# Kernel optimization log

Measured on AMD Instinct MI355X. Metric: run time of the kernel, lower is better.

Reference implementation:

```python
"""Hybrid bidirectional encoder trunk (DEPTH post-norm DeepNorm layers) applied to two request batches with shared weights.

Each layer:
  h = x @ w_in  -> [q | k | v | fnet channels | gate logits]   (one combined input projection)
  branch A: differential attention (8 heads, two softmax maps per head, A1 - lambda*A2, T5 relative bias shared by all layers)
  branch B: FNet mixing on 8 channel groups: Re(2-D DFT over (positions, group channels))
  each branch projected to D_MODEL, merged by per-channel sigmoid gates, one output projection
  x = LN(alpha*x + mixer(x));  x = LN(alpha*x + SwiGLU(x))
Inputs: x_prompt (BATCH, SEQ, D_MODEL), x_sample (DEC_BATCH, DEC_SEQ, D_MODEL) + weights.
Outputs: (y_prompt (BATCH, SEQ, D_MODEL), y_sample (DEC_BATCH, DEC_SEQ, D_MODEL)).
"""
import math
import jax, jax.numpy as jnp
from jax import lax

D_MODEL = 2048
BATCH = 16
SEQ = 2048
DEPTH = 2
DEC_BATCH = 4
DEC_SEQ = 8192

N_HEADS = 8
HEAD_DIM = 128
V_DIM = 2 * HEAD_DIM
QK_WIDTH = N_HEADS * 2 * HEAD_DIM
ATTN_WIDTH = N_HEADS * V_DIM
Q_BLOCK = 128
N_FGROUPS = 8
FGROUP_DIM = 128
FNET_WIDTH = N_FGROUPS * FGROUP_DIM
IN_WIDTH = 2 * QK_WIDTH + ATTN_WIDTH + FNET_WIDTH + 2 * D_MODEL
D_FF = ((8 * D_MODEL + 3 * 256 - 1) // (3 * 256)) * 256
N_BUCKETS = 32
MAX_DISTANCE = 128
ALPHA = (2.0 * DEPTH) ** 0.25
BETA = (8.0 * DEPTH) ** -0.25
LN_EPS = 1e-5


def _layernorm(x, g, b):
    xf = x.astype(jnp.float32)
    mu = jnp.mean(xf, axis=-1, keepdims=True)
    var = jnp.mean(jnp.square(xf - mu), axis=-1, keepdims=True)
    return ((xf - mu) * lax.rsqrt(var + LN_EPS) * g.astype(jnp.float32) + b.astype(jnp.float32)).astype(x.dtype)


def _rel_bucket(rel):
    """T5 bidirectional bucket of relative position rel = key_pos - query_pos (int32)."""
    nb = N_BUCKETS // 2
    ret = jnp.where(rel > 0, nb, 0)
    n = jnp.abs(rel)
    max_exact = nb // 2
    nf = jnp.maximum(n, 1).astype(jnp.float32)
    large = max_exact + (jnp.log(nf / max_exact) / math.log(MAX_DISTANCE / max_exact) * (nb - max_exact)).astype(jnp.int32)
    large = jnp.minimum(large, nb - 1)
    return ret + jnp.where(n < max_exact, n, large)


def _diff_attention(q, k, v, lam, rel_bias, lam_init):
    """q, k: (B, S, H, 2, d); v: (B, S, H, 2d). Returns (B, S, H, 2d)."""
    B, S = q.shape[0], q.shape[1]
    nblk = S // Q_BLOCK
    k1 = k[..., 0, :]
    k2 = k[..., 1, :]
    qb = (q * (HEAD_DIM ** -0.5)).reshape(B, nblk, Q_BLOCK, N_HEADS, 2, HEAD_DIM).transpose(1, 0, 3, 2, 4, 5)
    starts = jnp.arange(nblk, dtype=jnp.int32) * Q_BLOCK
    k_pos = jnp.arange(S, dtype=jnp.int32)
    lamf = lam.astype(jnp.float32)
    lam_full = jnp.exp(jnp.sum(lamf[0] * lamf[1])) - jnp.exp(jnp.sum(lamf[2] * lamf[3])) + lam_init

    def block(args):
        qblk, start = args
        q_pos = start + jnp.arange(Q_BLOCK, dtype=jnp.int32)
        bias = rel_bias[_rel_bucket(k_pos[None, :] - q_pos[:, None])]
        bias = bias.transpose(2, 0, 1).astype(jnp.float32)[None]
        s1 = jnp.einsum('bhqd,bshd->bhqs', qblk[..., 0, :], k1).astype(jnp.float32) + bias
        s2 = jnp.einsum('bhqd,bshd->bhqs', qblk[..., 1, :], k2).astype(jnp.float32) + bias
        a = jax.nn.softmax(s1, axis=-1) - lam_full * jax.nn.softmax(s2, axis=-1)
        return jnp.einsum('bhqs,bshd->bqhd', a.astype(v.dtype), v)

    o = lax.map(block, (qb, starts))
    return o.transpose(1, 0, 2, 3, 4).reshape(B, S, N_HEADS, V_DIM)


def _fourier_mix(f):
    """f: (B, S, FNET_WIDTH). Real part of orthonormal 2-D DFT over (positions, channels of each group)."""
    B, S = f.shape[0], f.shape[1]
    fg = f.reshape(B, S, N_FGROUPS, FGROUP_DIM).astype(jnp.float32)
    y = jnp.fft.fft2(fg, axes=(1, 3), norm="ortho").real
    return y.reshape(B, S, FNET_WIDTH).astype(f.dtype)


def _layer(x, l, rel_bias, w_in, b_gate, lam, subln_g, w_br_attn, w_br_fnet, w_out,
           ln1_g, ln1_b, w_gu, w_down, ln2_g, ln2_b):
    B, S = x.shape[0], x.shape[1]
    lam_init = 0.8 - 0.6 * math.exp(-0.3 * l)
    h = x @ w_in[l]
    o0 = QK_WIDTH
    o1 = o0 + QK_WIDTH
    o2 = o1 + ATTN_WIDTH
    o3 = o2 + FNET_WIDTH
    q = h[..., :o0].reshape(B, S, N_HEADS, 2, HEAD_DIM)
    k = h[..., o0:o1].reshape(B, S, N_HEADS, 2, HEAD_DIM)
    v = h[..., o1:o2].reshape(B, S, N_HEADS, V_DIM)
    f = h[..., o2:o3]
    g = h[..., o3:] + b_gate[l]

    o = _diff_attention(q, k, v, lam[l], rel_bias, lam_init)
    of = o.astype(jnp.float32)
    of = of * lax.rsqrt(jnp.mean(jnp.square(of), axis=-1, keepdims=True) + LN_EPS)
    o = (of * subln_g[l].astype(jnp.float32) * (1.0 - lam_init)).astype(x.dtype)
    y_attn = o.reshape(B, S, ATTN_WIDTH) @ w_br_attn[l]

    y_fnet = _fourier_mix(f) @ w_br_fnet[l]

    gates = jax.nn.sigmoid(g)
    merged = gates[..., :D_MODEL] * y_attn + gates[..., D_MODEL:] * y_fnet
    x = _layernorm(ALPHA * x + merged @ w_out[l], ln1_g[l], ln1_b[l])

    gu = x @ w_gu[l]
    y_ffn = (jax.nn.silu(gu[..., :D_FF]) * gu[..., D_FF:]) @ w_down[l]
    return _layernorm(ALPHA * x + y_ffn, ln2_g[l], ln2_b[l])


def _trunk(x, rel_bias, ln_in_g, ln_in_b, w_in, b_gate, lam, subln_g, w_br_attn, w_br_fnet,
           w_out, ln1_g, ln1_b, w_gu, w_down, ln2_g, ln2_b):
    x = _layernorm(x, ln_in_g, ln_in_b)
    for l in range(DEPTH):
        x = _layer(x, l, rel_bias, w_in, b_gate, lam, subln_g, w_br_attn, w_br_fnet, w_out,
                   ln1_g, ln1_b, w_gu, w_down, ln2_g, ln2_b)
    return x


def setup_inputs(seed: int = 0) -> dict:
    key = jax.random.key(seed)
    ks = jax.random.split(key, 20)
    f32 = jnp.float32

    def nrm(k, shape, scale):
        return jax.random.normal(k, shape, f32) * scale

    return {
        "x_prompt": nrm(ks[0], (BATCH, SEQ, D_MODEL), 1.0),
        "x_sample": nrm(ks[1], (DEC_BATCH, DEC_SEQ, D_MODEL), 1.0),
        "rel_bias": nrm(ks[2], (N_BUCKETS, N_HEADS), 0.5),
        "ln_in_g": 1.0 + nrm(ks[3], (D_MODEL,), 0.02),
        "ln_in_b": nrm(ks[4], (D_MODEL,), 0.02),
        "w_in": nrm(ks[5], (DEPTH, D_MODEL, IN_WIDTH), D_MODEL ** -0.5),
        "b_gate": nrm(ks[6], (DEPTH, 2 * D_MODEL), 0.02),
        "lam": nrm(ks[7], (DEPTH, 4, HEAD_DIM), 0.1),
        "subln_g": 1.0 + nrm(ks[8], (DEPTH, V_DIM), 0.02),
        "w_br_attn": nrm(ks[9], (DEPTH, ATTN_WIDTH, D_MODEL), ATTN_WIDTH ** -0.5),
        "w_br_fnet": nrm(ks[10], (DEPTH, FNET_WIDTH, D_MODEL), FNET_WIDTH ** -0.5),
        "w_out": nrm(ks[11], (DEPTH, D_MODEL, D_MODEL), BETA * D_MODEL ** -0.5),
        "ln1_g": 1.0 + nrm(ks[12], (DEPTH, D_MODEL), 0.02),
        "ln1_b": nrm(ks[13], (DEPTH, D_MODEL), 0.02),
        "w_gu": nrm(ks[14], (DEPTH, D_MODEL, 2 * D_FF), D_MODEL ** -0.5),
        "w_down": nrm(ks[15], (DEPTH, D_FF, D_MODEL), BETA * D_FF ** -0.5),
        "ln2_g": 1.0 + nrm(ks[16], (DEPTH, D_MODEL), 0.02),
        "ln2_b": nrm(ks[17], (DEPTH, D_MODEL), 0.02),
    }


def reference(x_prompt, x_sample, rel_bias, ln_in_g, ln_in_b, w_in, b_gate, lam, subln_g,
              w_br_attn, w_br_fnet, w_out, ln1_g, ln1_b, w_gu, w_down, ln2_g, ln2_b):
    y_prompt = _trunk(x_prompt, rel_bias, ln_in_g, ln_in_b, w_in, b_gate, lam, subln_g,
                      w_br_attn, w_br_fnet, w_out, ln1_g, ln1_b, w_gu, w_down, ln2_g, ln2_b)
    y_sample = _trunk(x_sample, rel_bias, ln_in_g, ln_in_b, w_in, b_gate, lam, subln_g,
                      w_br_attn, w_br_fnet, w_out, ln1_g, ln1_b, w_gu, w_down, ln2_g, ln2_b)
    return (y_prompt, y_sample)
```

## Files before the change

kernel.hip:

```cpp
#include <hip/hip_runtime.h>
#include <hip/hip_bf16.h>
#include <cstdio>
#include <cstdint>

#ifndef MK_PER_PHASE
#define MK_PER_PHASE 0
#endif

namespace pg8 {
#define PG8_LAS __attribute__((address_space(3)))
typedef unsigned short bf16_t;
typedef short bf16x8 __attribute__((ext_vector_type(8)));
typedef float f32x4 __attribute__((ext_vector_type(4)));
typedef unsigned u32x4 __attribute__((ext_vector_type(4)));
constexpr int BM = 256, BK = 64, HALF = 128, HTB = HALF * BK * 2, STAGE_BYTES = 8 * HTB, NXCD = 8, WGM = 4;

__host__ __device__ __forceinline__ int lds_byte(int r, int c) { const int st = (r >> 4) * 2 + (c >> 5), rr = r & 15, cc = c & 31, ob = rr * 64 + cc * 2; return st * 1024 + (ob ^ (((ob >> 9) & 1) << 5)); }
__host__ __device__ __forceinline__ void stage_rc(int b, int& R, int& C) { const int st = b / 1024, sb = b % 1024, swz = sb ^ (((sb >> 9) & 1) << 5); R = (st >> 1) * 16 + swz / 64; C = (st & 1) * 32 + (swz % 64) / 2; }
__host__ __device__ __forceinline__ int perm32(int rho) { const int n = rho >> 4, i = rho & 15; return 8 * (i >> 2) + 4 * n + (i & 3); }

struct Unit { int pm, pn; };

struct StaticOrder {
    int nM, nN, nwg, G, c;
// ... 11 lines not shown
    __device__ __forceinline__ const char* abase(const Unit& u) const { return A + (long)u.pm * aUnit; }
    __device__ __forceinline__ const char* bbase(const Unit& u) const { return B + (long)u.pn * bUnit + (long)u.pm * bPm; }
};
__device__ __forceinline__ ProbLin make_lin(const bf16_t* A, int lda, const bf16_t* B, int ldb, int K) {
    ProbLin p; p.A = (const char*)A; p.B = (const char*)B; p.aUnit = (long)BM * lda * 2; p.bUnit = (long)BM * ldb * 2; p.bPm = 0; p.rsA = (unsigned)lda; p.rsB = (unsigned)ldb;
    p.hsA = (long)HALF * lda * 2; p.hsB = (long)HALF * ldb * 2; p.K = K; return p;
}
struct ProbF0 {
    const char* A; const char* B; int lgN2; int K;
    unsigned rsA, rsB; long hsA, hsB;
    __device__ __forceinline__ const char* abase(const Unit& u) const { return A + (long)u.pm * (256L * 2048 * 2); }
    __device__ __forceinline__ const char* bbase(const Unit& u) const { const int bs = 2 * u.pn, b = bs >> lgN2, s2 = bs & ((1 << lgN2) - 1); return B + ((long)b * (128L << lgN2) + s2) * 4096L; }
};

typedef float f32x2_t_ __attribute__((ext_vector_type(2))); typedef __bf16 bf16x2_t_ __attribute__((ext_vector_type(2)));
__device__ __forceinline__ unsigned cvt_pk_bf16(float lo, float hi) { const f32x2_t_ v = {lo, hi}; return __builtin_bit_cast(unsigned, __builtin_convertvector(v, bf16x2_t_)); }
__device__ __forceinline__ float bf_lo(unsigned w) { return __uint_as_float(w << 16); }
__device__ __forceinline__ float bf_hi(unsigned w) { return __uint_as_float(w & 0xffff0000u); }
__device__ __forceinline__ float sigmoidf_(float x) { return __builtin_amdgcn_rcpf(1.0f + __expf(-x)); }

#define PG8_PACK8(v0, v1) ((u32x4){cvt_pk_bf16((v0)[0], (v0)[1]), cvt_pk_bf16((v0)[2], (v0)[3]), cvt_pk_bf16((v1)[0], (v1)[1]), cvt_pk_bf16((v1)[2], (v1)[3])})

struct EpiInProj {
    static constexpr bool PERM = true;
    bf16_t* qkv; bf16_t* gate; const float* bgate;
    __device__ __forceinline__ void operator()(const f32x4 (&acc)[2][2][4][2], const Unit& u, int wr, int wc, int fr, int fq) const {
        const int row0 = u.pm * BM + wr * 64 + fr; const bool isg = u.pn >= 24;
        const int colt = isg ? (u.pn - 24) * BM : u.pn * BM; bf16_t* base = isg ? gate : qkv; const int ldc = isg ? 4096 : 6144;
        const int col0 = colt + wc * 32 + 8 * fq;
        f32x4 bv[2][2];
#pragma unroll
        for (int bj = 0; bj < 2; ++bj)
#pragma unroll
            for (int n = 0; n < 2; ++n) bv[bj][n] = isg ? *(const f32x4*)(bgate + col0 + bj * HALF + 4 * n) * -1.4426950408889634f : (f32x4){0.f, 0.f, 0.f, 0.f};
#pragma unroll
        for (int ai = 0; ai < 2; ++ai)
#pragma unroll
            for (int m = 0; m < 4; ++m) { bf16_t* rowp = base + (size_t)(row0 + ai * HALF + m * 16) * ldc + col0;
#pragma unroll
                for (int bj = 0; bj < 2; ++bj) { f32x4 v0 = acc[ai][bj][m][0] + bv[bj][0], v1 = acc[ai][bj][m][1] + bv[bj][1];
                    if (isg) {
#pragma unroll
                        for (int e = 0; e < 4; ++e) { v0[e] = __builtin_amdgcn_rcpf(1.0f + __builtin_amdgcn_exp2f(v0[e])); v1[e] = __builtin_amdgcn_rcpf(1.0f + __builtin_amdgcn_exp2f(v1[e])); } }
                    *(u32x4*)(rowp + bj * HALF) = PG8_PACK8(v0, v1); } }
    }
};
struct EpiF0 {
    static constexpr bool PERM = true;
    bf16_t* Zt; int lgN2;
    __device__ __forceinline__ void operator()(const f32x4 (&acc)[2][2][4][2], const Unit& u, int wr, int wc, int fr, int fq) const {
#pragma unroll
        for (int bj = 0; bj < 2; ++bj) { const int bs = 2 * u.pn + bj, b = bs >> lgN2, s2 = bs & ((1 << lgN2) - 1);
#pragma unroll
            for (int ai = 0; ai < 2; ++ai)
#pragma unroll
                for (int m = 0; m < 4; ++m) { const int r = u.pm * BM + ai * HALF + wr * 64 + m * 16 + fr;
                    int part, g, c;
                    if (r < 520) { part = 0; g = r / 65; c = r - g * 65; } else { const int q = r - 520; part = 1; g = q / 63; c = q - g * 63 + 1; }
                    const u32x4 v = PG8_PACK8(acc[ai][bj][m][0], acc[ai][bj][m][1]);
                    const size_t a0 = (((((size_t)(b * 1024 + g * 128 + c)) << lgN2) + s2) * 2 + part) * 128 + wc * 32 + 8 * fq;
                    *(u32x4*)(Zt + a0) = v;
                    if (c != 0 && c != 64) { const size_t a1 = (((((size_t)(b * 1024 + g * 128 + 128 - c)) << lgN2) + s2) * 2 + part) * 128 + wc * 32 + 8 * fq;
                        const unsigned sg = part ? 0x80008000u : 0u; *(u32x4*)(Zt + a1) = (u32x4){v[0] ^ sg, v[1] ^ sg, v[2] ^ sg, v[3] ^ sg}; }
                    else *(u32x4*)(Zt + a0 + 128) = (u32x4){0u, 0u, 0u, 0u}; } }
    }
};
struct EpiF1 {
    static constexpr bool PERM = true;
    bf16_t* G2; int lgN2;
    __device__ __forceinline__ void operator()(const f32x4 (&acc)[2][2][4][2], const Unit& u, int wr, int wc, int fr, int fq) const {
#pragma unroll
        for (int bj = 0; bj < 2; ++bj) { const int n = u.pn * BM + bj * HALF + wc * 32 + 8 * fq, bc = n >> lgN2, s2 = n & ((1 << lgN2) - 1);
#pragma unroll
            for (int ai = 0; ai < 2; ++ai)
#pragma unroll
                for (int m = 0; m < 4; ++m) { const int k1 = wr * 64 + m * 16 + fr;
// ... 256 lines not shown
  float cb;
  if (dj <= -159) cb = cL;
  else if (dj >= 159) cb = cR;
  else { cb = 0.f; const int ib = dj - r32 + 4 * hi + 128;
#pragma unroll
    for (int r = 0; r < 16; ++r) { const int i0 = ib + (r & 3) + 8 * (r >> 2); p[r] += tab[min(max(i0, 0), 256)]; } }
  float pmax = p[0];
#pragma unroll
  for (int r = 1; r < 16; ++r) pmax = fmaxf(pmax, p[r]);
  { auto rr = __builtin_amdgcn_permlane32_swap(__float_as_uint(pmax), __float_as_uint(pmax), false, false);
    pmax = fmaxf(__uint_as_float(rr[0]), __uint_as_float(rr[1])) + cb; }
  float mn, alpha;
  if (__builtin_expect(__all(pmax - m_reg <= THR / SCALE), 1)) { mn = m_reg; alpha = 1.f; }
  else { mn = fmaxf(m_reg, pmax); alpha = __builtin_amdgcn_exp2f((m_reg - mn) * C); m_reg = mn;
    if (hi == 0) al_l[r32] = alpha; asm volatile("s_waitcnt lgkmcnt(0)" ::: "memory");
#pragma unroll
    for (int d = 0; d < 8; ++d)
#pragma unroll
      for (int r = 0; r < 16; ++r) o[d][r] *= al_l[crow(r, hi)]; }
  const float mnC = (cb - mn) * C;
  float ps = 0;
#pragma unroll
  for (int r = 0; r < 16; ++r) { p[r] = __builtin_amdgcn_exp2f(fmaf(p[r], C, mnC)); ps += p[r]; }
  { auto rr = __builtin_amdgcn_permlane32_swap(__float_as_uint(ps), __float_as_uint(ps), false, false);
    ps = __uint_as_float(rr[0]) + __uint_as_float(rr[1]); }
  l_reg = l_reg * alpha + ps;
#define PK4(P, BASE, OUT) do { unsigned a0 = cvtpk(P[BASE + 0], P[BASE + 1]), a1 = cvtpk(P[BASE + 2], P[BASE + 3]);   \
    unsigned b0 = cvtpk(P[BASE + 4], P[BASE + 5]), b1 = cvtpk(P[BASE + 6], P[BASE + 7]);                              \
    auto r0 = __builtin_amdgcn_permlane32_swap(a0, b0, false, false); auto r1 = __builtin_amdgcn_permlane32_swap(a1, b1, false, false); \
    u32x4 w = {r0[0], r1[0], r0[1], r1[1]}; OUT = *reinterpret_cast<bf16x8*>(&w); } while (0)
  PK4(p, 0, pa0); PK4(p, 8, pa1);
#undef PK4
}
template <int S, class Hook, class Dma> __device__ __forceinline__ void sub_step(f32x16 (&o)[8], ldsc_t k0, ldsc_t k1, ldsc_t k2, ldsc_t k3, int kd, ldsc_t vb, const bf16x8* qr, float& m_reg, float& l_reg, float* al_l,
                                                           int r32, int hi, int dj, const float* tab, float cL, float cR, const Hook& hook, const Dma& dma) {
  f32x16 p; bf16x8 pa0, pa1;
  qk_sub(p, k0 + S * 8192, k1 + S * 8192, k2 + S * 8192, k3 + S * 8192, kd, qr, hook);
  VG g0 = vload<0, S>(vb), g1 = vload<1, S>(vb);
  softmax_sub(p, m_reg, l_reg, pa0, pa1, o, al_l, r32, hi, dj, tab, cL, cR);
  SBAR(); __builtin_amdgcn_s_setprio(1);
  vmma(o[0], g0, pa0, pa1); dma(0); SBAR(); g0 = vload<2, S>(vb); SBAR();
  vmma(o[1], g1, pa0, pa1); dma(1); SBAR(); g1 = vload<3, S>(vb); SBAR();
  vmma(o[2], g0, pa0, pa1); dma(2); SBAR(); g0 = vload<4, S>(vb); SBAR();
  vmma(o[3], g1, pa0, pa1); dma(3); SBAR(); g1 = vload<5, S>(vb); SBAR();
  vmma(o[4], g0, pa0, pa1); SBAR(); g0 = vload<6, S>(vb); SBAR();
  vmma(o[5], g1, pa0, pa1); SBAR(); g1 = vload<7, S>(vb); SBAR();
  vmma(o[6], g0, pa0, pa1); SBAR(); vmma(o[7], g1, pa0, pa1); __builtin_amdgcn_s_setprio(0); SBAR();
}

__device__ __forceinline__ void attn_unit(const bf16* __restrict__ qkvb, int seq, int q0, int h, ldsp_t ldsb, float* wsc, const float* tab, float lam) {
  int tid_ = threadIdx.x; asm volatile("" : "+v"(tid_));
  const int tid = tid_, wid = __builtin_amdgcn_readfirstlane(tid >> 6), lane = tid & 63, r32 = lane & 31, hi = lane >> 5, mapw = wid >> 2, rg = wid & 3;
  float* ws = wsc + wid * 64; float* li_l = ws; float* al_l = ws + 32;
  float m_reg = -1e30f, l_reg = 0; bf16x8 qr[8]; f32x16 o[8];
#pragma unroll
  for (int d = 0; d < 8; ++d) o[d] = f32x16{};
  const int q0w = q0 + rg * 32;
  const bf16* Qw = qkvb + (long)(q0w + r32) * LD + h * 256 + mapw * 128 + hi * 8;
#pragma unroll
  for (int d0 = 0; d0 < 8; ++d0) qr[d0] = *reinterpret_cast<const bf16x8*>(Qw + d0 * 16);
  unsigned koff0, voff0;
  { const int row = 4 * wid + (lane >> 4), c = (lane & 15) ^ (row & 15); koff0 = (unsigned)(row * LD + 2048 + h * 256 + c * 8) * 2u; }
  { const int subt = 2 * wid + (lane >> 5), kk = ((subt >> 3) << 3) | ((lane & 31) >> 2), key = (kk & ~0xC) | ((kk & 4) << 1) | ((kk & 8) >> 1), col = (subt & 7) * 32 + 8 * (lane & 3);
    voff0 = (unsigned)(key * LD + 4096 + h * 256 + col) * 2u; }
  const char* kvb = (const char*)qkvb;
  const long tstep = 64L * LD * 2;
#define DMA_K1(g_, b, i_) __builtin_amdgcn_global_load_lds((const unsigned*)((g_) + (((i_) & 1) * 32 * LD * 2 + ((i_) >> 1) * 256) + koff0), (__attribute__((address_space(3))) unsigned*)(ldsb + (b) * STAGE + (wid + 8 * (i_)) * 1024), 16, 0, 0)
#define DMA_V1(g_, b, i_) __builtin_amdgcn_global_load_lds((const unsigned*)((g_) + ((i_) * 16 * LD * 2) + voff0), (__attribute__((address_space(3))) unsigned*)(ldsb + (b) * STAGE + V_OFF + (wid + 8 * (i_)) * 1024), 16, 0, 0)
  const int NT = seq / 64;
  const float cL = __int_as_float(__builtin_amdgcn_readfirstlane(__float_as_int(tab[0]))), cR = __int_as_float(__builtin_amdgcn_readfirstlane(__float_as_int(tab[256])));
  ldsc_t kp[4];
#pragma unroll
  for (int d = 0; d < 4; ++d) kp[d] = (ldsc_t)ldsb + (mapw * 16384 + r32 * 256 + ((d * 32 + hi * 16) ^ ((r32 & 15) << 4)));
  const int kd = (r32 & 8) ? -128 : 128;
  const ldsc_t vp = (ldsc_t)ldsb + (V_OFF + v_rd_base(lane));
  { _Pragma("unroll") for (int i = 0; i < 4; ++i) { DMA_K1(kvb, 0, i); DMA_V1(kvb, 0, i); } }
  asm volatile("s_waitcnt vmcnt(0)" : "+v"(qr[0]), "+v"(qr[1]), "+v"(qr[2]), "+v"(qr[3]), "+v"(qr[4]), "+v"(qr[5]), "+v"(qr[6]), "+v"(qr[7]) :: "memory");
  for (int j = 0; j < NT; ++j) {
    const int bo = (j & 1) * STAGE; const int bn = (j + 1) & 1; const bool more = j + 1 < NT;
    const char* gn = kvb + (long)(j + 1) * tstep;
    asm volatile("s_waitcnt vmcnt(0)" ::: "memory");
    asm volatile("" ::: "memory"); __builtin_amdgcn_s_barrier(); asm volatile("" ::: "memory");
    sub_step<0>(o, kp[0] + bo, kp[1] + bo, kp[2] + bo, kp[3] + bo, kd, vp + bo, qr, m_reg, l_reg, al_l, r32, hi, 64 * j - q0w, tab, cL, cR, [&](int i) { if (more) DMA_K1(gn, bn, i); }, [&](int i) { if (more) DMA_V1(gn, bn, i); });
    sub_step<1>(o, kp[0] + bo, kp[1] + bo, kp[2] + bo, kp[3] + bo, kd, vp + bo, qr, m_reg, l_reg, al_l, r32, hi, 64 * j + 32 - q0w, tab, cL, cR, [](int) {}, [](int) {});
  }
  if (hi == 0) li_l[r32] = l_reg; asm volatile("s_waitcnt lgkmcnt(0)" ::: "memory");
  float rli[16];
#pragma unroll
  for (int r = 0; r < 16; ++r) rli[r] = __builtin_amdgcn_rcpf(li_l[crow(r, hi)]);
  typedef __attribute__((address_space(3))) float* ldsf_t;
  const ldsf_t df = (ldsf_t)ldsb + (rg * 32 + 4 * hi) * 256;
  asm volatile("s_waitcnt lgkmcnt(0)" ::: "memory"); __builtin_amdgcn_s_barrier(); asm volatile("" ::: "memory");
  if (mapw) {
#pragma unroll
    for (int r = 0; r < 16; ++r)
#pragma unroll
      for (int d = 0; d < 8; ++d) df[((r & 3) + 8 * (r >> 2)) * 256 + ((d * 32 + r32) ^ ((d >> 1) << 2) ^ ((r & 3) << 4))] = -lam * o[d][r] * rli[r];
  }
  asm volatile("s_waitcnt lgkmcnt(0)" ::: "memory"); __builtin_amdgcn_s_barrier(); asm volatile("" ::: "memory");
  if (!mapw) {
#pragma unroll
    for (int r = 0; r < 16; ++r)
#pragma unroll
      for (int d = 0; d < 8; ++d) { const ldsf_t p_ = df + (((r & 3) + 8 * (r >> 2)) * 256 + ((d * 32 + r32) ^ ((d >> 1) << 2) ^ ((r & 3) << 4))); *p_ = *p_ + o[d][r] * rli[r]; }
  }
#undef DMA_K1
#undef DMA_V1
}
#undef SBAR
}

constexpr int NWAVES = 8;
constexpr int DM = 2048, TOK = 65536, TC = 16384, NCHUNK = 4, DEPTH = 2;
constexpr int INW = 11264, QKVW = 6144, GATEW = 4096, DFF = 5632, NIN = 10240;
constexpr float LN_EPS = 1e-5f;
constexpr float ALPHA = 1.4142135623730951f;

// ... 87 lines not shown
        if (nloc == 0u) { xcd_barrier_complete(bar, b.x, nloc, nx); b.st[0] = nloc; b.st[1] = nx; }
        const unsigned old = xb_add(&bar[XB_XSUB(b.x)], 1u);
        const unsigned gen = old / nloc;
        if (old + 1u == (gen + 1u) * nloc) {
            __builtin_amdgcn_fence(__ATOMIC_RELEASE, "agent");
            asm volatile("s_waitcnt vmcnt(0)" ::: "memory");
            const unsigned og = xb_add(&bar[XB_TOP], 1u);
            const unsigned tg = og / nx;
            if (og + 1u == (tg + 1u) * nx) xb_add(&bar[XB_TOPGEN], 1u);
            else XB_SPIN(xb_ld(&bar[XB_TOPGEN]) == tg, bar);
            __builtin_amdgcn_fence(__ATOMIC_ACQUIRE, "agent");
            xb_add(&bar[XB_XGEN(b.x)], 1u);
            asm volatile("s_waitcnt vmcnt(0)" ::: "memory");
        } else {
            XB_SPIN(xb_ld(&bar[XB_XGEN(b.x)]) == gen, bar);
            __builtin_amdgcn_fence(__ATOMIC_ACQUIRE, "agent");
            asm volatile("s_waitcnt vmcnt(0)" ::: "memory");
        }
    }
    __syncthreads();
}

struct Frame {
    LAS unsigned char* lds;
    int tid, lane, wave;
    int vcu, G;
};
__device__ __forceinline__ float wave_sum(float v, int lane) {
#pragma unroll
    for (int o = 1; o < 64; o <<= 1) v += __uint_as_float((unsigned)__builtin_amdgcn_ds_bpermute((lane ^ o) << 2, (int)__float_as_uint(v)));
    return v;
}
#define PHASE_TID() do { int t_ = threadIdx.x; asm volatile("" : "+v"(t_)); F.tid = t_; F.lane = t_ & 63; F.wave = __builtin_amdgcn_readfirstlane(t_ >> 6); asm volatile("" : "+s"(F.vcu), "+s"(F.G)); } while (0)
__device__ __forceinline__ void p0_transpose_item(const float* W, size_t ldsrc, int srccol0, int k0, bf16* WT, size_t Kd, int dstrow0, LAS float* scr, int lane, float scl = 1.0f) {
#pragma unroll 8
    for (int i = 0; i < 32; ++i) { const int kk = 2 * i + (lane >> 5); scr[kk * 33 + (lane & 31)] = W[(size_t)(k0 + kk) * ldsrc + srccol0 + (lane & 31)] * scl; }
    LDS_WAIT(); asm volatile("" ::: "memory");
    const int c = lane & 7;
#pragma unroll
    for (int j = 0; j < 4; ++j) { const int n = (lane >> 3) + 8 * j; const LAS float* s = scr + (8 * c) * 33 + n;
        v4u o; o.x = pk2(s[0 * 33], s[1 * 33]); o.y = pk2(s[2 * 33], s[3 * 33]); o.z = pk2(s[4 * 33], s[5 * 33]); o.w = pk2(s[6 * 33], s[7 * 33]);
        *(GAS v4u*)(WT + (size_t)(dstrow0 + n) * Kd + k0 + 8 * c) = o; }
    LDS_WAIT(); asm volatile("" ::: "memory");
}
__device__ __forceinline__ void p0_transpose_item_g(const float* W, size_t ldsrc, int srccol0, int k0, bf16* WT, size_t Kd, int dstrow0, LAS float* scr, int lane, const float* gam, const float* bet, float* c1p, float* c2p) {
    float s1 = 0.f, s2 = 0.f;
#pragma unroll 8
    for (int i = 0; i < 32; ++i) { const int kk = 2 * i + (lane >> 5); const float w = W[(size_t)(k0 + kk) * ldsrc + srccol0 + (lane & 31)];
        const float wr = __uint_as_float(f2bf(w * gam[k0 + kk]) << 16); scr[kk * 33 + (lane & 31)] = wr; s1 += wr; s2 += bet[k0 + kk] * w; }
    s1 += __uint_as_float((unsigned)__builtin_amdgcn_ds_bpermute((lane ^ 32) << 2, (int)__float_as_uint(s1)));
    s2 += __uint_as_float((unsigned)__builtin_amdgcn_ds_bpermute((lane ^ 32) << 2, (int)__float_as_uint(s2)));
    if (lane < 32) { c1p[dstrow0 + lane] = s1; c2p[dstrow0 + lane] = s2; }
    LDS_WAIT(); asm volatile("" ::: "memory");
    const int c = lane & 7;
#pragma unroll
    for (int j = 0; j < 4; ++j) { const int n = (lane >> 3) + 8 * j; const LAS float* s = scr + (8 * c) * 33 + n;
        v4u o; o.x = pk2(s[0 * 33], s[1 * 33]); o.y = pk2(s[2 * 33], s[3 * 33]); o.z = pk2(s[4 * 33], s[5 * 33]); o.w = pk2(s[6 * 33], s[7 * 33]);
        *(GAS v4u*)(WT + (size_t)(dstrow0 + n) * Kd + k0 + 8 * c) = o; }
    LDS_WAIT(); asm volatile("" ::: "memory");
}
__device__ __forceinline__ void ln_rows(const Frame& F, const float* src, float* dstf, bf16* dstb, float* must, const float* gam, const float* bet, int nrows, bool poison) {
    const int gw = F.vcu * NWAVES + F.wave, NGW = F.G * NWAVES;
    f32x4 vn[8];
    if (gw < nrows) { const GAS f32x4* xr = (const GAS f32x4*)(src + (size_t)gw * DM) + F.lane;
#pragma unroll
        for (int j = 0; j < 8; ++j) vn[j] = xr[64 * j]; }
    for (int m = gw; m < nrows; m += NGW) {
        f32x4 v[8]; float s = 0.f;
#pragma unroll
// ... 84 lines not shown
#define SEAM(k) do { if ((k) + 1 < hi) { XcdBarrier bb_ = bar; asm volatile("" : "+s"(bb_.bar), "+s"(bb_.x)); xcd_barrier(bb_); } } while (0)

#define P_XB ((bf16*)karg(21))
#define P_QKV ((bf16*)karg(22))
#define P_GATE ((bf16*)karg(23))
#define P_ZT ((bf16*)karg(24))
#define P_MERGED ((bf16*)karg(24))
#define P_G2 ((bf16*)karg(25))
#define P_OB ((bf16*)karg(26))
#define P_YB ((bf16*)karg(21))
#define P_ACT ((bf16*)karg(22))
#define P_SCR ((float*)karg(21))
#define P_DFT1 ((bf16*)karg(27))
#define P_XC (KOUT + (size_t)c * TC * DM)
#define WL(off) ((const pg8::bf16_t*)((const unsigned char*)karg(30 + l) + (unsigned)(off)))
#define P_M2(lg) ((const pg8::bf16_t*)karg((lg) == 4 ? 28 : 29))
#define P_MUST ((float*)karg(32))
#define P_RB ((bf16*)karg(33))
#define P_C1P ((float*)karg(34))
#define P_C2P ((float*)karg(35))
#define P_C12 ((float*)karg(36))
#define P_STATP ((float*)karg(37))
    if (IN(0)) {
        PHASE_TID();
        const int gw = F.vcu * NWAVES + F.wave, NGW = F.G * NWAVES;
        {
            LAS float* scr = (LAS float*)(F.lds + RING_OFF + F.wave * 16384);
            constexpr int I_IN = 32 * 320, I_A = 32 * 64, I_F2 = 16 * 64, I_O = 32 * 64, I_GU = 32 * 352, I_D = 88 * 64;
            constexpr int I_LAYER = I_IN + I_A + I_F2 + I_O + I_GU + I_D;
            for (int it = gw; it < DEPTH * I_LAYER; it += NGW) {
                const int l = it / I_LAYER; int r = it % I_LAYER;
                unsigned char* wl = (unsigned char*)karg(30 + l);
                if (r < I_IN) { const int kb = r / 320, nb = r % 320, n0 = nb * 32; const int sc = n0 < QKVW ? n0 : n0 + 1024;
                    p0_transpose_item(KIN(5) + (size_t)l * DM * INW, INW, sc, kb * 64, (bf16*)(wl + W_IN), DM, n0, scr, F.lane, n0 < QKVW ? 1.0f : -1.4426950408889634f); continue; } r -= I_IN;
                if (r < I_A) { const int kb = r / 64, nb = r % 64; p0_transpose_item(KIN(9) + (size_t)l * DM * DM, DM, nb * 32, kb * 64, (bf16*)(wl + W_A), DM, nb * 32, scr, F.lane); continue; } r -= I_A;
                if (r < I_F2) { const int kb = r / 64, nb = r % 64; p0_transpose_item(KIN(10) + (size_t)l * 1024 * DM, DM, nb * 32, kb * 64, (bf16*)(wl + W_F2), 1024, nb * 32, scr, F.lane); continue; } r -= I_F2;
                if (r < I_O) { const int kb = r / 64, nb = r % 64; p0_transpose_item(KIN(11) + (size_t)l * DM * DM, DM, nb * 32, kb * 64, (bf16*)(wl + W_O), DM, nb * 32, scr, F.lane); continue; } r -= I_O;
                if (r < I_GU) { const int kb = r / 352, nb = r % 352, n0 = nb * 32, t = n0 >> 8, j = n0 & 255; const int sc = j < 128 ? 128 * t + j : DFF + 128 * t + (j - 128);
                    p0_transpose_item_g(KIN(14) + (size_t)l * DM * INW, INW, sc, kb * 64, (bf16*)(wl + W_GU), DM, n0, scr, F.lane, KIN(12) + (size_t)l * DM, KIN(13) + (size_t)l * DM,
                                        P_C1P + ((size_t)l * 32 + kb) * INW, P_C2P + ((size_t)l * 32 + kb) * INW); continue; } r -= I_GU;
                { const int kb = r / 64, nb = r % 64; p0_transpose_item(KIN(15) + (size_t)l * DFF * DM, DM, nb * 32, kb * 64, (bf16*)(wl + W_D), DFF, nb * 32, scr, F.lane); }
            }
        }
        __syncthreads();
        {
            const int part = F.wave >> 2, cb = F.wave & 3, r32 = F.lane & 31, hi = F.lane >> 5;
            LAS float* ctab = (LAS float*)(F.lds + RING_OFF); LAS float* stab = ctab + 128;
            if (F.tid < 128) { float sv, cv; sincospif((float)F.tid * (1.0f / 64.0f), &sv, &cv); ctab[F.tid] = cv * 0.08838834764831845f; stab[F.tid] = -sv * 0.08838834764831845f; }
            __syncthreads();
            const LAS float* tb = part ? stab : ctab;
            att3::bf16x8 th[8], tl[8];
#pragma unroll
            for (int s = 0; s < 8; ++s) { att3::u32x4 wh_, wl_;
#pragma unroll
                for (int e2 = 0; e2 < 4; ++e2) { unsigned hh[2], ll[2];
#pragma unroll
                    for (int q = 0; q < 2; ++q) { const int c = 16 * s + 8 * hi + 2 * e2 + q; const float t = tb[(c * (cb * 32 + r32)) & 127]; hh[q] = f2bf(t); ll[q] = f2bf(t - __uint_as_float(hh[q] << 16)); }
                    wh_[e2] = hh[0] | (hh[1] << 16); wl_[e2] = ll[0] | (ll[1] << 16); }
                th[s] = __builtin_bit_cast(att3::bf16x8, wh_); tl[s] = __builtin_bit_cast(att3::bf16x8, wl_); asm volatile("" : "+v"(th[s]), "+v"(tl[s])); }
            for (int item = F.vcu; item < DEPTH * 8 * 32; item += F.G) {
                const int l = item >> 8, g = (item >> 5) & 7, kb = item & 31, k0 = kb * 64;
                const float* src = KIN(5) + (size_t)l * DM * INW + (size_t)(k0 + r32) * INW + QKVW + g * 128 + 8 * hi;
                bf16* dst = (bf16*)((unsigned char*)karg(30 + l) + (unsigned)W_F) + k0 + r32;
#pragma unroll
                for (int nt = 0; nt < 2; ++nt) {
                    att3::f32x16 acc = {};
#pragma unroll
// ... 16 lines not shown
                    for (int r = 0; r < 16; ++r) { const int cp = cb * 32 + 4 * hi + (r & 3) + 8 * (r >> 2);
                        const bool ok = part ? (cp >= 1 && cp <= 63) : (cp <= 64); const int row = part ? 520 + g * 63 + cp - 1 : g * 65 + cp;
                        if (ok) dst[(size_t)row * DM + nt * 32] = (bf16)f2bf(acc[r]); if ((r & 3) == 3) __builtin_amdgcn_sched_barrier(0); }
                }
            }
        }
        {
            const int gt = F.vcu * (NWAVES * 64) + F.tid, NGT = F.G * NWAVES * 64;
            for (int e8 = gt; e8 < (256 * 256 + 8 * 256 * 512 + 32 * 256 * 512) / 8; e8 += NGT) {
                float v[8]; bf16* dst;
                if (e8 < 256 * 256 / 8) {
                    const int row = e8 >> 5, c0 = (e8 & 31) * 8, pp = row >> 7, k1 = row & 127;
#pragma unroll
                    for (int i = 0; i < 8; ++i) { const int col = c0 + i, p = col >> 7, s1 = col & 127; float sv, cv; sincospif((float)((k1 * s1) & 127) * (1.0f / 64.0f), &sv, &cv);
                        v[i] = (pp == p ? cv : (pp == 0 ? sv : -sv)) * 0.08838834764831845f; }
                    dst = P_DFT1 + (size_t)e8 * 8;
                } else {
                    int q = e8 - 256 * 256 / 8; int lgN2; bf16* base;
                    if (q < 8 * 256 * 512 / 8) { lgN2 = 4; base = (bf16*)karg(28); } else { q -= 8 * 256 * 512 / 8; lgN2 = 6; base = (bf16*)karg(29); }
                    const int N2 = 1 << lgN2, S = 128 << lgN2, gk = 256 >> lgN2;
                    const int gi = q >> 14, rem = q & 16383, m = rem >> 6, kk0 = (rem & 63) * 8;
                    const int k1l = m >> lgN2, k2 = m & (N2 - 1), k = gi * gk + k1l + 128 * k2;
                    const float sc = lgN2 == 4 ? 0.25f : 0.125f;
#pragma unroll
                    for (int i = 0; i < 8; ++i) { const int kk = kk0 + i, k1lp = kk >> (lgN2 + 1), pp = (kk >> lgN2) & 1, s2 = kk & (N2 - 1);
                        float sv, cv; sincospif((float)((s2 * k) & (S - 1)) * (2.0f / (float)S), &sv, &cv);
                        v[i] = (k1lp == k1l) ? (pp ? sv : cv) * sc : 0.f; }
                    dst = base + (size_t)q * 8;
                }
                v4u o; o.x = pk2(v[0], v[1]); o.y = pk2(v[2], v[3]); o.z = pk2(v[4], v[5]); o.w = pk2(v[6], v[7]);
                *(GAS v4u*)dst = o;
            }
        }
        if (!MK_PER_PHASE) ln_rows(F, KIN(0), nullptr, P_XB, P_MUST, KIN(3), KIN(4), TC, false);
        SEAM(0);
    }

    for (int it = 0; it < N_IT; ++it) {
        const int c = it >> 1, l = it & 1, P = 1 + it * PH_PER_IT;
        if (hi <= P || lo >= P + PH_PER_IT) continue;
        const int lgN2 = c < 2 ? 4 : 6, S = 128 << lgN2, Bc = TC / S;

        if (IN(P + 0)) {
            PHASE_TID();
            if (it == 0) {
                const int gt = F.vcu * (NWAVES * 64) + F.tid, NGT = F.G * NWAVES * 64;
                for (int e = gt; e < 2 * 2 * INW; e += NGT) { const int ll = e / (2 * INW), which = (e / INW) & 1, n = e % INW;
                    const float* p = (which ? P_C2P : P_C1P) + (size_t)ll * 32 * INW + n; float s = 0.f;
                    for (int kb = 0; kb < 32; ++kb) s += p[(size_t)kb * INW];
                    P_C12[((size_t)ll * 2 + which) * INW + n] = s; }
            }
            if (MK_PER_PHASE || it != 0) {
            if (l == 0) {
                const float* xin = c < 2 ? KIN(0) + (size_t)c * TC * DM : KIN(1) + (size_t)(c - 2) * TC * DM;
                ln_rows(F, xin, nullptr, P_XB, P_MUST, KIN(3), KIN(4), TC, false);
                if (c > 0) ln_rows_b(F, P_RB, KOUT + (size_t)(c - 1) * TC * DM, nullptr, nullptr, KIN(16) + DM, KIN(17) + DM, TC, false);

            } else {
                ln_rows_b(F, P_RB, nullptr, P_XB, P_MUST, KIN(16), KIN(17), TC, false);
            }
            SEAM(P + 0);
            }
        }
        if (IN(P + 1)) {
            PHASE_TID();
            { pg8::ProbLin g = pg8::make_lin((const pg8::bf16_t*)P_XB, DM, WL(W_IN), DM, DM); pg8::StaticOrder So; So.init(TC, NIN, F.G, (int)blockIdx.x);
              pg8::EpiInProj E{(pg8::bf16_t*)P_QKV, (pg8::bf16_t*)P_GATE, KIN(6) + (size_t)l * GATEW};
              pg8::gemm_phase(F.lds + RING_OFF, g, So, E); }
            { pg8::ProbF0 g; g.A = (const char*)WL(W_F); g.B = (const char*)P_XB; g.lgN2 = lgN2; g.K = DM; g.rsA = DM; g.rsB = (unsigned)DM << lgN2; g.hsA = 128L * DM * 2; g.hsB = DM * 2;
              pg8::StaticOrder So; So.init(1024, TC, F.G, (int)blockIdx.x);
              pg8::EpiF0 E{(pg8::bf16_t*)P_ZT, lgN2};
              pg8::gemm_phase(F.lds + RING_OFF, g, So, E); }
            SEAM(P + 1);
        }
        if (IN(P + 2)) {
            PHASE_TID();
            float lamfull;
            { const float* lm = KIN(7) + (size_t)l * 512; const float a = lm[F.lane] * lm[128 + F.lane] + lm[64 + F.lane] * lm[192 + F.lane];
              const float b2 = lm[256 + F.lane] * lm[384 + F.lane] + lm[320 + F.lane] * lm[448 + F.lane];
              const float laminit = l == 0 ? 0.2f : 0.35550906759096926f;
              lamfull = __uint_as_float(__builtin_amdgcn_readfirstlane(__float_as_uint(__expf(wave_sum(a, F.lane)) - __expf(wave_sum(b2, F.lane)) + laminit))); }
            const float oml = l == 0 ? 0.8f : 0.64449093240903074f;
            __syncthreads();
            const int nqb = S / 128;
            for (int ui = 0; ui < 4; ++ui) {
                const int uid = ui * F.G + F.vcu; if (uid >= Bc * 8 * nqb) break;
                const int bh = uid >> lgN2, qb = uid & (nqb - 1), b = bh >> 3, h = bh & 7;
                att3::attn_unit((const att3::bf16*)P_QKV + (size_t)b * S * QKVW, S, qb * 128, h, F.lds + RING_OFF, (float*)(lds + WSC_OFF), (const float*)(lds + TAB_OFF) + h * 260, lamfull);
                __syncthreads();
                PHASE_TID();
                {
                    const int row = F.tid >> 2, qd = F.tid & 3;
                    const LAS float* drow = (const LAS float*)(F.lds + RING_OFF) + row * 256; const int sw = (qd << 2) ^ ((row & 3) << 4);
                    f32x4 av[16]; float ssq = 0.f;
#pragma unroll
                    for (int j = 0; j < 16; ++j) { av[j] = *(const LAS f32x4*)(drow + ((qd * 64 + 4 * j) ^ sw)); ssq += (av[j].x * av[j].x + av[j].y * av[j].y) + (av[j].z * av[j].z + av[j].w * av[j].w); }
                    ssq += __uint_as_float((unsigned)__builtin_amdgcn_ds_bpermute((F.lane ^ 1) << 2, (int)__float_as_uint(ssq)));
                    ssq += __uint_as_float((unsigned)__builtin_amdgcn_ds_bpermute((F.lane ^ 2) << 2, (int)__float_as_uint(ssq)));
                    const float rs = oml / sqrtf(ssq * (1.0f / 256.0f) + LN_EPS);
                    int lq = l; asm volatile("" : "+s"(lq));
                    const f32x4* sg = (const f32x4*)(KIN(8) + lq * 256 + qd * 64);
                    bf16* orow = P_OB + ((size_t)b * S + qb * 128 + row) * DM + h * 256 + qd * 64;
#pragma unroll
                    for (int j = 0; j < 8; ++j) { const f32x4 a = av[2 * j], c2 = av[2 * j + 1], g0 = sg[2 * j], g1 = sg[2 * j + 1];
                        v4u w; w.x = pk2(a.x * rs * g0.x, a.y * rs * g0.y); w.y = pk2(a.z * rs * g0.z, a.w * rs * g0.w); w.z = pk2(c2.x * rs * g1.x, c2.y * rs * g1.y); w.w = pk2(c2.z * rs * g1.z, c2.w * rs * g1.w);
                        *(v4u*)(orow + 8 * j) = w; }
                }
                __syncthreads();
            }
            { pg8::ProbLin g = pg8::make_lin((const pg8::bf16_t*)P_DFT1, 256, (const pg8::bf16_t*)P_ZT, 256, 256); pg8::StaticOrder So; So.init(256, TC * 8, F.G, (int)blockIdx.x);
              pg8::EpiF1 E{(pg8::bf16_t*)P_G2, lgN2};
              pg8::gemm_phase(F.lds + RING_OFF, g, So, E); }
            SEAM(P + 2);
        }
        if (IN(P + 3)) {
            PHASE_TID();
            const pg8::bf16_t* M2 = P_M2(lgN2);
            pg8::ProbLin g = pg8::make_lin(M2, 512, (const pg8::bf16_t*)P_G2, 2 * S, 512); g.bPm = 512 * 2;
            pg8::StaticOrder So; So.init(S, Bc * 1024, F.G, (int)blockIdx.x);
            pg8::EpiF2 E{(pg8::bf16_t*)P_YB, lgN2};
            pg8::gemm_phase(F.lds + RING_OFF, g, So, E);
        }
        if (IN(P + 4)) {
            PHASE_TID();
            pg8::ProbLin g = pg8::make_lin((const pg8::bf16_t*)P_OB, DM, WL(W_A), DM, DM); pg8::StaticOrder So; So.init(TC, DM, F.G, (int)blockIdx.x);
            pg8::EpiGate<false> E{(pg8::bf16_t*)P_MERGED, (const pg8::bf16_t*)P_GATE, 0};
            pg8::gemm_phase(F.lds + RING_OFF, g, So, E);
            SEAM(P + 4);
        }
        if (IN(P + 5)) {
            PHASE_TID();
            pg8::ProbLin g = pg8::make_lin((const pg8::bf16_t*)P_YB, 1024, WL(W_F2), 1024, 1024); pg8::StaticOrder So; So.init(TC, DM, F.G, (int)blockIdx.x);
            pg8::EpiGate<true> E{(pg8::bf16_t*)P_MERGED, (const pg8::bf16_t*)P_GATE, 2048};
// ... 78 lines not shown
```

Before: 23.78 ms.

## Restructure attention sub-steps, revert gate prescale, and move the initial layernorm

The attention inner loop now runs both QK sub-products up front, then does softmax and PV for each half, and spreads the V-prefetch DMA calls over PV steps. The gate sigmoid goes back to an expf-based sigmoid with an unscaled bias, and the matching -log2(e) weight prescale is removed from the transpose. The initial layernorm moves out of phase 0 into the per-chunk phase, and the oml constant moves into the per-row block. These are mixed scheduling changes that shift register pressure and overlap in attention, at the cost of a few extra ALU ops in the gate epilogue.

```diff
diff --git a/kernel.hip b/kernel.hip
--- a/kernel.hip
+++ b/kernel.hip
@@ -67,7 +67,7 @@
 #pragma unroll
         for (int bj = 0; bj < 2; ++bj)
 #pragma unroll
-            for (int n = 0; n < 2; ++n) bv[bj][n] = isg ? *(const f32x4*)(bgate + col0 + bj * HALF + 4 * n) * -1.4426950408889634f : (f32x4){0.f, 0.f, 0.f, 0.f};
+            for (int n = 0; n < 2; ++n) bv[bj][n] = isg ? *(const f32x4*)(bgate + col0 + bj * HALF + 4 * n) : (f32x4){0.f, 0.f, 0.f, 0.f};
 #pragma unroll
         for (int ai = 0; ai < 2; ++ai)
 #pragma unroll
@@ -76,7 +76,7 @@
                 for (int bj = 0; bj < 2; ++bj) { f32x4 v0 = acc[ai][bj][m][0] + bv[bj][0], v1 = acc[ai][bj][m][1] + bv[bj][1];
                     if (isg) {
 #pragma unroll
-                        for (int e = 0; e < 4; ++e) { v0[e] = __builtin_amdgcn_rcpf(1.0f + __builtin_amdgcn_exp2f(v0[e])); v1[e] = __builtin_amdgcn_rcpf(1.0f + __builtin_amdgcn_exp2f(v1[e])); } }
+                        for (int e = 0; e < 4; ++e) { v0[e] = sigmoidf_(v0[e]); v1[e] = sigmoidf_(v1[e]); } }
                     *(u32x4*)(rowp + bj * HALF) = PG8_PACK8(v0, v1); } }
     }
 };
@@ -399,20 +399,15 @@
   PK4(p, 0, pa0); PK4(p, 8, pa1);
 #undef PK4
 }
-template <int S, class Hook, class Dma> __device__ __forceinline__ void sub_step(f32x16 (&o)[8], ldsc_t k0, ldsc_t k1, ldsc_t k2, ldsc_t k3, int kd, ldsc_t vb, const bf16x8* qr, float& m_reg, float& l_reg, float* al_l,
-                                                           int r32, int hi, int dj, const float* tab, float cL, float cR, const Hook& hook, const Dma& dma) {
-  f32x16 p; bf16x8 pa0, pa1;
-  qk_sub(p, k0 + S * 8192, k1 + S * 8192, k2 + S * 8192, k3 + S * 8192, kd, qr, hook);
-  VG g0 = vload<0, S>(vb), g1 = vload<1, S>(vb);
-  softmax_sub(p, m_reg, l_reg, pa0, pa1, o, al_l, r32, hi, dj, tab, cL, cR);
+template <int S, class Dma> __device__ __forceinline__ void pv_run(f32x16 (&o)[8], ldsc_t vb, VG g0, VG g1, bf16x8 pa0, bf16x8 pa1, const Dma& dma) {
   SBAR(); __builtin_amdgcn_s_setprio(1);
   vmma(o[0], g0, pa0, pa1); dma(0); SBAR(); g0 = vload<2, S>(vb); SBAR();
   vmma(o[1], g1, pa0, pa1); dma(1); SBAR(); g1 = vload<3, S>(vb); SBAR();
   vmma(o[2], g0, pa0, pa1); dma(2); SBAR(); g0 = vload<4, S>(vb); SBAR();
   vmma(o[3], g1, pa0, pa1); dma(3); SBAR(); g1 = vload<5, S>(vb); SBAR();
-  vmma(o[4], g0, pa0, pa1); SBAR(); g0 = vload<6, S>(vb); SBAR();
-  vmma(o[5], g1, pa0, pa1); SBAR(); g1 = vload<7, S>(vb); SBAR();
-  vmma(o[6], g0, pa0, pa1); SBAR(); vmma(o[7], g1, pa0, pa1); __builtin_amdgcn_s_setprio(0); SBAR();
+  vmma(o[4], g0, pa0, pa1); dma(4); SBAR(); g0 = vload<6, S>(vb); SBAR();
+  vmma(o[5], g1, pa0, pa1); dma(5); SBAR(); g1 = vload<7, S>(vb); SBAR();
+  vmma(o[6], g0, pa0, pa1); dma(6); SBAR(); vmma(o[7], g1, pa0, pa1); dma(7); __builtin_amdgcn_s_setprio(0); SBAR();
 }
 
 __device__ __forceinline__ void attn_unit(const bf16* __restrict__ qkvb, int seq, int q0, int h, ldsp_t ldsb, float* wsc, const float* tab, float lam) {
@@ -448,8 +443,17 @@
     const char* gn = kvb + (long)(j + 1) * tstep;
     asm volatile("s_waitcnt vmcnt(0)" ::: "memory");
     asm volatile("" ::: "memory"); __builtin_amdgcn_s_barrier(); asm volatile("" ::: "memory");
-    sub_step<0>(o, kp[0] + bo, kp[1] + bo, kp[2] + bo, kp[3] + bo, kd, vp + bo, qr, m_reg, l_reg, al_l, r32, hi, 64 * j - q0w, tab, cL, cR, [&](int i) { if (more) DMA_K1(gn, bn, i); }, [&](int i) { if (more) DMA_V1(gn, bn, i); });
-    sub_step<1>(o, kp[0] + bo, kp[1] + bo, kp[2] + bo, kp[3] + bo, kd, vp + bo, qr, m_reg, l_reg, al_l, r32, hi, 64 * j + 32 - q0w, tab, cL, cR, [](int) {}, [](int) {});
+    {
+      f32x16 p0, p1; bf16x8 pa0, pa1;
+      qk_sub(p0, kp[0] + bo, kp[1] + bo, kp[2] + bo, kp[3] + bo, kd, qr, [&](int i) { if (more) DMA_K1(gn, bn, i); });
+      qk_sub(p1, kp[0] + bo + 8192, kp[1] + bo + 8192, kp[2] + bo + 8192, kp[3] + bo + 8192, kd, qr, [](int) {});
+      { VG g0 = vload<0, 0>(vp + bo), g1 = vload<1, 0>(vp + bo);
+        softmax_sub(p0, m_reg, l_reg, pa0, pa1, o, al_l, r32, hi, 64 * j - q0w, tab, cL, cR);
+        pv_run<0>(o, vp + bo, g0, g1, pa0, pa1, [&](int i) { if (more && i < 4) DMA_V1(gn, bn, i); }); }
+      { VG g0 = vload<0, 1>(vp + bo), g1 = vload<1, 1>(vp + bo);
+        softmax_sub(p1, m_reg, l_reg, pa0, pa1, o, al_l, r32, hi, 64 * j + 32 - q0w, tab, cL, cR);
+        pv_run<1>(o, vp + bo, g0, g1, pa0, pa1, [](int) {}); }
+    }
   }
   if (hi == 0) li_l[r32] = l_reg; asm volatile("s_waitcnt lgkmcnt(0)" ::: "memory");
   float rli[16];
@@ -603,9 +607,9 @@
     return v;
 }
 #define PHASE_TID() do { int t_ = threadIdx.x; asm volatile("" : "+v"(t_)); F.tid = t_; F.lane = t_ & 63; F.wave = __builtin_amdgcn_readfirstlane(t_ >> 6); asm volatile("" : "+s"(F.vcu), "+s"(F.G)); } while (0)
-__device__ __forceinline__ void p0_transpose_item(const float* W, size_t ldsrc, int srccol0, int k0, bf16* WT, size_t Kd, int dstrow0, LAS float* scr, int lane, float scl = 1.0f) {
+__device__ __forceinline__ void p0_transpose_item(const float* W, size_t ldsrc, int srccol0, int k0, bf16* WT, size_t Kd, int dstrow0, LAS float* scr, int lane) {
 #pragma unroll 8
-    for (int i = 0; i < 32; ++i) { const int kk = 2 * i + (lane >> 5); scr[kk * 33 + (lane & 31)] = W[(size_t)(k0 + kk) * ldsrc + srccol0 + (lane & 31)] * scl; }
+    for (int i = 0; i < 32; ++i) { const int kk = 2 * i + (lane >> 5); scr[kk * 33 + (lane & 31)] = W[(size_t)(k0 + kk) * ldsrc + srccol0 + (lane & 31)]; }
     LDS_WAIT(); asm volatile("" ::: "memory");
     const int c = lane & 7;
 #pragma unroll
@@ -756,7 +760,7 @@
                 const int l = it / I_LAYER; int r = it % I_LAYER;
                 unsigned char* wl = (unsigned char*)karg(30 + l);
                 if (r < I_IN) { const int kb = r / 320, nb = r % 320, n0 = nb * 32; const int sc = n0 < QKVW ? n0 : n0 + 1024;
-                    p0_transpose_item(KIN(5) + (size_t)l * DM * INW, INW, sc, kb * 64, (bf16*)(wl + W_IN), DM, n0, scr, F.lane, n0 < QKVW ? 1.0f : -1.4426950408889634f); continue; } r -= I_IN;
+                    p0_transpose_item(KIN(5) + (size_t)l * DM * INW, INW, sc, kb * 64, (bf16*)(wl + W_IN), DM, n0, scr, F.lane); continue; } r -= I_IN;
                 if (r < I_A) { const int kb = r / 64, nb = r % 64; p0_transpose_item(KIN(9) + (size_t)l * DM * DM, DM, nb * 32, kb * 64, (bf16*)(wl + W_A), DM, nb * 32, scr, F.lane); continue; } r -= I_A;
                 if (r < I_F2) { const int kb = r / 64, nb = r % 64; p0_transpose_item(KIN(10) + (size_t)l * 1024 * DM, DM, nb * 32, kb * 64, (bf16*)(wl + W_F2), 1024, nb * 32, scr, F.lane); continue; } r -= I_F2;
                 if (r < I_O) { const int kb = r / 64, nb = r % 64; p0_transpose_item(KIN(11) + (size_t)l * DM * DM, DM, nb * 32, kb * 64, (bf16*)(wl + W_O), DM, nb * 32, scr, F.lane); continue; } r -= I_O;
@@ -839,7 +843,6 @@
                 *(GAS v4u*)dst = o;
             }
         }
-        if (!MK_PER_PHASE) ln_rows(F, KIN(0), nullptr, P_XB, P_MUST, KIN(3), KIN(4), TC, false);
         SEAM(0);
     }
 
@@ -857,7 +860,6 @@
                     for (int kb = 0; kb < 32; ++kb) s += p[(size_t)kb * INW];
                     P_C12[((size_t)ll * 2 + which) * INW + n] = s; }
             }
-            if (MK_PER_PHASE || it != 0) {
             if (l == 0) {
                 const float* xin = c < 2 ? KIN(0) + (size_t)c * TC * DM : KIN(1) + (size_t)(c - 2) * TC * DM;
                 ln_rows(F, xin, nullptr, P_XB, P_MUST, KIN(3), KIN(4), TC, false);
@@ -867,7 +869,6 @@
                 ln_rows_b(F, P_RB, nullptr, P_XB, P_MUST, KIN(16), KIN(17), TC, false);
             }
             SEAM(P + 0);
-            }
         }
         if (IN(P + 1)) {
             PHASE_TID();
@@ -887,7 +888,6 @@
               const float b2 = lm[256 + F.lane] * lm[384 + F.lane] + lm[320 + F.lane] * lm[448 + F.lane];
               const float laminit = l == 0 ? 0.2f : 0.35550906759096926f;
               lamfull = __uint_as_float(__builtin_amdgcn_readfirstlane(__float_as_uint(__expf(wave_sum(a, F.lane)) - __expf(wave_sum(b2, F.lane)) + laminit))); }
-            const float oml = l == 0 ? 0.8f : 0.64449093240903074f;
             __syncthreads();
             const int nqb = S / 128;
             for (int ui = 0; ui < 4; ++ui) {
@@ -904,8 +904,9 @@
                     for (int j = 0; j < 16; ++j) { av[j] = *(const LAS f32x4*)(drow + ((qd * 64 + 4 * j) ^ sw)); ssq += (av[j].x * av[j].x + av[j].y * av[j].y) + (av[j].z * av[j].z + av[j].w * av[j].w); }
                     ssq += __uint_as_float((unsigned)__builtin_amdgcn_ds_bpermute((F.lane ^ 1) << 2, (int)__float_as_uint(ssq)));
                     ssq += __uint_as_float((unsigned)__builtin_amdgcn_ds_bpermute((F.lane ^ 2) << 2, (int)__float_as_uint(ssq)));
+                    int lq = l; asm volatile("" : "+s"(lq));
+                    const float oml = lq == 0 ? 0.8f : 0.64449093240903074f;
                     const float rs = oml / sqrtf(ssq * (1.0f / 256.0f) + LN_EPS);
-                    int lq = l; asm volatile("" : "+s"(lq));
                     const f32x4* sg = (const f32x4*)(KIN(8) + lq * 256 + qd * 64);
                     bf16* orow = P_OB + ((size_t)b * S + qb * 128 + row) * DM + h * 256 + qd * 64;
 #pragma unroll
```

Result: no change. 23.60 ms (-0.8%).
